# Performance work log

Measured on AMD Instinct MI355X. Metric: run time of the kernel, lower is better.

Reference implementation:

```python
"""Hybrid decoder trunk: DEPTH layers, each with sandwich-normalised parallel token mixers followed by a sandwich-normalised SwiGLU FFN.

Three token mixers read the same RMS-normalised input through one combined input projection:
  A) multi-head latent attention (low-rank q / kv latents, decoupled shared rotary key),
  B) short gated depthwise convolution y = B * conv3(C * x_in),
  C) forgetting attention (softmax logits plus cumulative log forget-gate bias).
Each branch is projected to D_MODEL, the branches are merged with per-channel sigmoid gates
computed from the input, then one output projection. 16 learned meta tokens are prepended
before layer 0 and removed at the end.

Inputs : x (BATCH, SEQ, D_MODEL) float32 plus per-layer parameters (leading DEPTH axis).
Output : (BATCH, SEQ, D_MODEL).
"""
import jax, jax.numpy as jnp
from jax import lax
import numpy as np

D_MODEL = 2048
BATCH = 4
SEQ = 2048
DEPTH = 4

N_META = 16
BLOCK = 128
EPS = 1e-6
NEG_INF = -1e30
ROPE_THETA = 10000.0
MLA_HEADS = 8
MLA_Q_RANK = 512
MLA_KV_RANK = 512
MLA_NOPE = 128
MLA_ROPE = 64
MLA_V = 128
CONV_WIDTH = 1024
CONV_K = 3
FOX_HEADS = 8
FOX_HEAD_DIM = 128
FORGET_BIAS_MEAN = 2.0
N_BRANCH = 3
BRANCH_WIDTH = 1024
D_FF = -(-8 * D_MODEL // (3 * 256)) * 256
FOX_WIDTH = FOX_HEADS * FOX_HEAD_DIM
IN_SPLITS = (MLA_Q_RANK, MLA_KV_RANK, MLA_ROPE,
             CONV_WIDTH, CONV_WIDTH, CONV_WIDTH,
             FOX_WIDTH, FOX_WIDTH, FOX_WIDTH, FOX_HEADS,
             N_BRANCH * D_MODEL)
D_IN = sum(IN_SPLITS)


def _split_points():
    return [int(v) for v in np.cumsum(IN_SPLITS)[:-1]]


def rms_norm(x, g):
    xf = x.astype(jnp.float32)
    y = xf * lax.rsqrt(jnp.mean(xf * xf, axis=-1, keepdims=True) + EPS) * g.astype(jnp.float32)
    return y.astype(x.dtype)


def rope_tables(length):
    inv_freq = 1.0 / (ROPE_THETA ** (jnp.arange(0, MLA_ROPE, 2, dtype=jnp.float32) / MLA_ROPE))
    ang = jnp.arange(length, dtype=jnp.float32)[:, None] * inv_freq[None, :]
    return jnp.cos(ang)[:, None, :], jnp.sin(ang)[:, None, :]


def apply_rope(x, cos, sin):
    xf = x.astype(jnp.float32)
    x1, x2 = xf[..., : MLA_ROPE // 2], xf[..., MLA_ROPE // 2:]
    return jnp.concatenate([x1 * cos - x2 * sin, x1 * sin + x2 * cos], axis=-1).astype(x.dtype)


def to_heads(t, n_heads):
    b, l, _ = t.shape
    return t.reshape(b, l, n_heads, -1).transpose(0, 2, 1, 3)


def blocked_causal_attention(q, k, v, scale, decay=None):
    """Causal softmax attention swept over 128-query blocks.
    q, k: (B, H, L, dk); v: (B, H, L, dv); decay: optional (B, H, L) float32 cumulative
    log forget gates c, adding c[t] - c[s] to logit[t, s].
    The sequence is front-padded so real tokens start on a block boundary and the
    meta tokens form a leading partial block; padded keys are masked."""
    b, h, l, _ = q.shape
    pad = (-l) % BLOCK
    padw = ((0, 0), (0, 0), (pad, 0), (0, 0))
    qp, kp, vp = jnp.pad(q, padw), jnp.pad(k, padw), jnp.pad(v, padw)
    lp = l + pad
    nb = lp // BLOCK
    kpos = jnp.arange(lp)
    key_ok = kpos >= pad
    q_blocks = qp.reshape(b, h, nb, BLOCK, -1).transpose(2, 0, 1, 3, 4)
    dp = None if decay is None else jnp.pad(decay, ((0, 0), (0, 0), (pad, 0)))

    def attend(qi, i, di):
        s = jnp.einsum('bhqd,bhkd->bhqk', qi, kp, preferred_element_type=jnp.float32) * scale
        if di is not None:
            s = s + (di[..., :, None] - dp[:, :, None, :])
        qpos = i * BLOCK + jnp.arange(BLOCK)
        mask = (kpos[None, :] <= qpos[:, None]) & key_ok[None, :]
        p = jax.nn.softmax(jnp.where(mask, s, NEG_INF), axis=-1).astype(vp.dtype)
        return jnp.einsum('bhqk,bhkd->bhqd', p, vp)

    idx = jnp.arange(nb)
    if decay is None:
        out = lax.map(lambda a: attend(a[0], a[1], None), (q_blocks, idx))
    else:
        d_blocks = dp.reshape(b, h, nb, BLOCK).transpose(2, 0, 1, 3)
        out = lax.map(lambda a: attend(a[0], a[1], a[2]), (q_blocks, idx, d_blocks))
    out = out.transpose(1, 2, 0, 3, 4).reshape(b, h, lp, -1)
    return out[:, :, pad:]


def hybrid_mixer(h, w_in, b_forget, g_q_lat, g_kv_lat, w_uq, w_ukv, conv_w, w_branch, w_out, cos, sin):
    b, l, _ = h.shape
    proj = h @ w_in
    (c_q, c_kv, k_pe, conv_b, conv_c, conv_x,
     f_q, f_k, f_v, f_logit, gate_logit) = jnp.split(proj, _split_points(), axis=-1)

    q = (rms_norm(c_q, g_q_lat) @ w_uq).reshape(b, l, MLA_HEADS, MLA_NOPE + MLA_ROPE)
    q_nope, q_pe = q[..., :MLA_NOPE], apply_rope(q[..., MLA_NOPE:], cos, sin)
    kv = (rms_norm(c_kv, g_kv_lat) @ w_ukv).reshape(b, l, MLA_HEADS, MLA_NOPE + MLA_V)
    k_nope, v_a = kv[..., :MLA_NOPE], kv[..., MLA_NOPE:]
    k_pe = apply_rope(k_pe[:, :, None, :], cos, sin)
    q_a = jnp.concatenate([q_nope, q_pe], axis=-1)
    k_a = jnp.concatenate([k_nope, jnp.broadcast_to(k_pe, (b, l, MLA_HEADS, MLA_ROPE))], axis=-1)
    o_a = blocked_causal_attention(q_a.transpose(0, 2, 1, 3), k_a.transpose(0, 2, 1, 3),
                                   v_a.transpose(0, 2, 1, 3), (MLA_NOPE + MLA_ROPE) ** -0.5)
    o_a = o_a.transpose(0, 2, 1, 3).reshape(b, l, MLA_HEADS * MLA_V)

    u = conv_c * conv_x
    u = lax.conv_general_dilated(u, conv_w[:, None, :].astype(u.dtype), window_strides=(1,),
                                 padding=[(CONV_K - 1, 0)], dimension_numbers=('NWC', 'WIO', 'NWC'),
                                 feature_group_count=CONV_WIDTH)
    o_b = conv_b * u

    log_f = jax.nn.log_sigmoid(f_logit.astype(jnp.float32) + b_forget.astype(jnp.float32))
    c = jnp.cumsum(log_f, axis=1).transpose(0, 2, 1)
    o_c = blocked_causal_attention(to_heads(f_q, FOX_HEADS), to_heads(f_k, FOX_HEADS),
                                   to_heads(f_v, FOX_HEADS), FOX_HEAD_DIM ** -0.5, decay=c)
    o_c = o_c.transpose(0, 2, 1, 3).reshape(b, l, FOX_WIDTH)

    o = jnp.stack([o_a, o_b, o_c], axis=2)
    y = jnp.einsum('blnw,nwd->blnd', o, w_branch)
    gates = jax.nn.sigmoid(gate_logit.astype(jnp.float32)).astype(h.dtype).reshape(b, l, N_BRANCH, D_MODEL)
    merged = jnp.sum(gates * y, axis=2)
    return merged @ w_out


def swiglu(h, w_ffn_in, w_ffn_out):
    g, u = jnp.split(h @ w_ffn_in, 2, axis=-1)
    return (jax.nn.silu(g) * u) @ w_ffn_out


def setup_inputs(seed: int = 0) -> dict:
    key = jax.random.key(seed)
    ks = jax.random.split(key, 18)
    f32 = jnp.float32

    def dense(k, shape, fan_in):
        return jax.random.normal(k, shape, f32) * fan_in ** -0.5

    def gain(k, shape):
        return 1.0 + 0.05 * jax.random.normal(k, shape, f32)

    return {
        "x": jax.random.normal(ks[0], (BATCH, SEQ, D_MODEL), f32),
        "meta": jax.random.normal(ks[1], (N_META, D_MODEL), f32),
        "w_in": dense(ks[2], (DEPTH, D_MODEL, D_IN), D_MODEL),
        "b_forget": FORGET_BIAS_MEAN + 0.1 * jax.random.normal(ks[3], (DEPTH, FOX_HEADS), f32),
        "g_q_lat": gain(ks[4], (DEPTH, MLA_Q_RANK)),
        "g_kv_lat": gain(ks[5], (DEPTH, MLA_KV_RANK)),
        "w_uq": dense(ks[6], (DEPTH, MLA_Q_RANK, MLA_HEADS * (MLA_NOPE + MLA_ROPE)), MLA_Q_RANK),
        "w_ukv": dense(ks[7], (DEPTH, MLA_KV_RANK, MLA_HEADS * (MLA_NOPE + MLA_V)), MLA_KV_RANK),
        "conv_w": dense(ks[8], (DEPTH, CONV_K, CONV_WIDTH), CONV_K),
        "w_branch": dense(ks[9], (DEPTH, N_BRANCH, BRANCH_WIDTH, D_MODEL), BRANCH_WIDTH),
        "w_out": dense(ks[10], (DEPTH, D_MODEL, D_MODEL), D_MODEL),
        "w_ffn_in": dense(ks[11], (DEPTH, D_MODEL, 2 * D_FF), D_MODEL),
        "w_ffn_out": dense(ks[12], (DEPTH, D_FF, D_MODEL), D_FF),
        "g_mix_pre": gain(ks[13], (DEPTH, D_MODEL)),
        "g_mix_post": gain(ks[14], (DEPTH, D_MODEL)),
        "g_ffn_pre": gain(ks[15], (DEPTH, D_MODEL)),
        "g_ffn_post": gain(ks[16], (DEPTH, D_MODEL)),
    }


def reference(x, meta, w_in, b_forget, g_q_lat, g_kv_lat, w_uq, w_ukv, conv_w, w_branch, w_out,
              w_ffn_in, w_ffn_out, g_mix_pre, g_mix_post, g_ffn_pre, g_ffn_post):
    b, s, _ = x.shape
    length = N_META + s
    h = jnp.concatenate([jnp.broadcast_to(meta[None].astype(x.dtype), (b, N_META, D_MODEL)), x], axis=1)
    cos, sin = rope_tables(length)
    for layer in range(DEPTH):
        hn = rms_norm(h, g_mix_pre[layer])
        mix = hybrid_mixer(hn, w_in[layer], b_forget[layer], g_q_lat[layer], g_kv_lat[layer],
                           w_uq[layer], w_ukv[layer], conv_w[layer], w_branch[layer], w_out[layer], cos, sin)
        h = h + rms_norm(mix, g_mix_post[layer])
        hn = rms_norm(h, g_ffn_pre[layer])
        h = h + rms_norm(swiglu(hn, w_ffn_in[layer], w_ffn_out[layer]), g_ffn_post[layer])
    return h[:, N_META:]
```

## Files before the change

### kernel.hip

```cpp
#include <hip/hip_runtime.h>
#include <cstdio>
#include <cstdint>

#ifndef MK_ONE_LAUNCH
#define MK_ONE_LAUNCH 1
#endif
#ifndef FAST_GEMM
#define FAST_GEMM 1
#endif
#ifndef FAST_ATTN
#define FAST_ATTN 1
#endif

#define GAS __attribute__((address_space(1)))
#define LAS __attribute__((address_space(3)))
typedef unsigned short bf16_t;
typedef short bf16x8 __attribute__((ext_vector_type(8)));
typedef float f32x4 __attribute__((ext_vector_type(4)));
typedef float f32x2 __attribute__((ext_vector_type(2)));
typedef unsigned u32x4 __attribute__((ext_vector_type(4)));
typedef unsigned u32x2 __attribute__((ext_vector_type(2)));
typedef __bf16 bf16x2_t __attribute__((ext_vector_type(2)));

constexpr int DM = 2048, NBATCH = 4, SEQ = 2048, DEPTH = 4, NMETA = 16, LSEQ = SEQ + NMETA;
// ... 8 lines not shown

constexpr size_t al256(size_t x) { return (x + 255) & ~(size_t)255; }
constexpr size_t WS_CTL = 0, CTL_ZERO_BYTES = 1u << 20;
constexpr size_t SZ_W1 = (size_t)N1 * DM * 2, SZ_WUQ = (size_t)1536 * 512 * 2, SZ_WUKV = (size_t)2048 * 512 * 2, SZ_WBR = (size_t)DM * 3072 * 2,
                 SZ_WOUT = (size_t)DM * DM * 2, SZ_WF1 = (size_t)2 * DFF * DM * 2, SZ_WF2 = (size_t)DM * DFF * 2;
constexpr size_t WO_W1 = 0, WO_WUQ = WO_W1 + SZ_W1, WO_WUKV = WO_WUQ + SZ_WUQ, WO_WBR = WO_WUKV + SZ_WUKV, WO_WOUT = WO_WBR + SZ_WBR,
                 WO_WF1 = WO_WOUT + SZ_WOUT, WO_WF2 = WO_WF1 + SZ_WF1, W_LAYER = WO_WF2 + SZ_WF2;
constexpr size_t WS_W = CTL_ZERO_BYTES;
constexpr size_t WS_H = al256(WS_W + DEPTH * W_LAYER);
constexpr size_t WS_HN = al256(WS_H + (size_t)MP * DM * 4);
constexpr size_t WS_PROJ = al256(WS_HN + (size_t)MP * DM * 2);
constexpr size_t WS_MISC = al256(WS_PROJ + (size_t)MP * N1 * 2);
constexpr size_t WS_CQN = al256(WS_MISC + (size_t)MP * 128 * 4);
constexpr size_t WS_CKVN = al256(WS_CQN + (size_t)MP * 512 * 2);
constexpr size_t WS_QA = al256(WS_CKVN + (size_t)MP * 512 * 2);
constexpr size_t WS_KA = al256(WS_QA + (size_t)MP * 1536 * 2);
constexpr size_t WS_VA = al256(WS_KA + (size_t)MP * 1536 * 2);
constexpr size_t WS_CB = al256(WS_VA + (size_t)MP * 1024 * 2);
constexpr size_t WS_OCAT = al256(WS_CB + (size_t)32 * CBLD * 4);
constexpr size_t WS_MIXF = al256(WS_OCAT + (size_t)MP * 3072 * 2);
constexpr size_t WS_MERGED = al256(WS_MIXF + (size_t)MP * DM * 4);
constexpr size_t WS_ACT = al256(WS_MERGED + (size_t)MP * DM * 2);
constexpr size_t WS_ROPE = al256(WS_ACT + (size_t)MP * DFF * 2);
constexpr size_t WS_END = al256(WS_ROPE + (size_t)LSEQ * 32 * 2 * 4);

constexpr int NWAVES = 8, NTHREADS = NWAVES * 64;
constexpr int LDS_BYTES = 147456;
constexpr int RING_BYTES = 131072, MISC_OFF = RING_BYTES + 320;
constexpr int NPHASES = 1 + 10 * DEPTH;

__device__ __forceinline__ unsigned cvtpk(float lo, float hi) { f32x2 v = {lo, hi}; bf16x2_t b = __builtin_convertvector(v, bf16x2_t); return __builtin_bit_cast(unsigned, b); }
__device__ __forceinline__ float bf2f(unsigned short u) { return __uint_as_float((unsigned)u << 16); }
__device__ __forceinline__ float bflo(unsigned w) { return __uint_as_float(w << 16); }
__device__ __forceinline__ float bfhi(unsigned w) { return __uint_as_float(w & 0xffff0000u); }
__device__ __forceinline__ float wave_sum(float v) {
#pragma unroll
    for (int o = 1; o < 64; o <<= 1) v += __shfl_xor(v, o);
    return v;
}
__device__ __forceinline__ float wave_max(float v) {
#pragma unroll
    for (int o = 1; o < 64; o <<= 1) v = fmaxf(v, __shfl_xor(v, o));
    return v;
}
__device__ __forceinline__ float sigmoidf_(float x) { return __builtin_amdgcn_rcpf(1.0f + __builtin_amdgcn_exp2f(-1.4426950408889634f * x)); }
__device__ __forceinline__ int row_of(int b, int t) { return t < NMETA ? MREAL + t : b * SEQ + t - NMETA; }
__device__ __forceinline__ int t_of(int r) { return r < MREAL ? NMETA + (r & (SEQ - 1)) : ((r - MREAL) & (NMETA - 1)); }
#define LDS_WAIT() asm volatile("s_waitcnt lgkmcnt(0)" ::: "memory")
#define VM_WAIT() asm volatile("s_waitcnt vmcnt(0)" ::: "memory")

#define XB_TMO      128
// ... 74 lines not shown
    }
};
struct SchedG2 {
    const char* Akv; const char* Bkv; const char* Aq; const char* Bq; int G, c;
    __device__ __forceinline__ bool next(int i, Unit& u) const {
        int L = i * G + c; if (L >= NPM * 14) return false;
        if (L < NPM * 8) { tile_decode(L, NPM, 8, u.pm, u.pn); u.tag = 0; u.A = Akv + (size_t)u.pm * 256 * 1024; u.B = Bkv + (size_t)u.pn * 256 * 1024; }
        else { L -= NPM * 8; tile_decode(L, NPM, 6, u.pm, u.pn); u.tag = 1; u.A = Aq + (size_t)u.pm * 256 * 1024; u.B = Bq + (size_t)u.pn * 256 * 1024; }
        return true;
    }
};
struct SchedG3 {
    const char* A; const char* B; int G, c;
    __device__ __forceinline__ bool next(int i, Unit& u) const {
        const int br = i % 3, L = (i / 3) * G + c; if (L >= NPM * 8) return false;
        tile_decode(L, NPM, 8, u.pm, u.pn); u.tag = br;
        u.A = A + ((size_t)u.pm * 256 * 3072 + br * 1024) * 2; u.B = B + ((size_t)u.pn * 256 * 3072 + br * 1024) * 2; return true;
    }
};

__device__ __forceinline__ void st_bf4(bf16_t* p, f32x4 v) { u32x2 w; w.x = cvtpk(v[0], v[1]); w.y = cvtpk(v[2], v[3]); *(u32x2*)p = w; }
struct EpiG1 {
    static constexpr bool CHAIN = false;
    bf16_t* proj; float* misc;
    __device__ __forceinline__ void operator()(int, int row, int pn, int cj, f32x4& lo, f32x4& hi) const {
        if (pn >= PC_GATE / 256) {
#pragma unroll
            for (int e = 0; e < 4; ++e) { lo[e] = fmaxf(sigmoidf_(lo[e]), 7.888609052210118e-31f); hi[e] = fmaxf(sigmoidf_(hi[e]), 7.888609052210118e-31f); }
        }
        bf16_t* p = proj + (size_t)row * N1 + pn * 256 + cj;
        st_bf4(p, lo); st_bf4(p + 128, hi);
        if (pn == PC_MISC / 256) *(f32x4*)(misc + (size_t)row * 128 + cj) = lo;
    }
};
struct EpiG2 {
    static constexpr bool CHAIN = false;
    bf16_t* qa; bf16_t* ka; bf16_t* va; const float* rope;
    __device__ __forceinline__ void qcols(int row, int col, f32x4 v) const {
        const int h = col / HQK, j = col - h * HQK;
        if (j >= 128) {
            const int i0 = (j - 128) >> 1; const float* rp = rope + ((size_t)t_of(row) * 32 + i0) * 2;
            const f32x4 cs = *(const f32x4*)rp;
            v = (f32x4){v[0] * cs[0] - v[1] * cs[1], v[0] * cs[1] + v[1] * cs[0], v[2] * cs[2] - v[3] * cs[3], v[2] * cs[3] + v[3] * cs[2]};
        }
        st_bf4(qa + (size_t)row * 1536 + col, v);
    }
    __device__ __forceinline__ void operator()(int tag, int row, int pn, int cj, f32x4& lo, f32x4& hi) const {
        if (tag == 0) { st_bf4(ka + (size_t)row * 1536 + pn * HQK + cj, lo); st_bf4(va + (size_t)row * 1024 + pn * 128 + cj, hi); }
// ... 3 lines not shown
struct EpiG3 {
    static constexpr bool CHAIN = true;
    const bf16_t* proj; bf16_t* merged;
    __device__ __forceinline__ void one(int tag, int row, int col, f32x4& v) const {
        const bf16_t* gp = proj + (size_t)row * N1 + PC_GATE + tag * DM + col;
        const u32x2 g = *(const u32x2*)gp;
        f32x4 f = {bflo(g.x), bfhi(g.x), bflo(g.y), bfhi(g.y)};
        if (tag < 2) { const u32x2 gn = *(const u32x2*)(gp + DM);
            f = (f32x4){f[0] * __builtin_amdgcn_rcpf(bflo(gn.x)), f[1] * __builtin_amdgcn_rcpf(bfhi(gn.x)), f[2] * __builtin_amdgcn_rcpf(bflo(gn.y)), f[3] * __builtin_amdgcn_rcpf(bfhi(gn.y))}; }
        v = v * f;
        if (tag == 2) st_bf4(merged + (size_t)row * DM + col, v);
    }
    __device__ __forceinline__ void operator()(int tag, int row, int pn, int cj, f32x4& lo, f32x4& hi) const { one(tag, row, pn * 256 + cj, lo); one(tag, row, pn * 256 + 128 + cj, hi); }
};
struct EpiF32 {
    static constexpr bool CHAIN = false;
    float* out;
    __device__ __forceinline__ void operator()(int, int row, int pn, int cj, f32x4& lo, f32x4& hi) const {
        float* p = out + (size_t)row * DM + pn * 256 + cj; *(f32x4*)p = lo; *(f32x4*)(p + 128) = hi;
    }
};
struct EpiG5 {
    static constexpr bool CHAIN = false;
    bf16_t* act;
    __device__ __forceinline__ void operator()(int, int row, int pn, int cj, f32x4& lo, f32x4& hi) const {
        f32x4 v;
#pragma unroll
        for (int e = 0; e < 4; ++e) v[e] = lo[e] * sigmoidf_(lo[e]) * hi[e];
        st_bf4(act + (size_t)row * DFF + pn * 128 + cj, v);
    }
};

template <class EF, class Sched>
__device__ __forceinline__ void gemm_simple(int K, int lda, int ldb, const Sched& S, const EF& E) {
    const int tid = threadIdx.x, wid = tid >> 6, lane = tid & 63, wr = wid >> 2, q = wid & 3, fr = lane & 15, fq = lane >> 4;
    Unit u;
#pragma unroll 1
    for (int i = 0; S.next(i, u); ++i) {
        const bf16_t* Ab = (const bf16_t*)u.A; const bf16_t* Bb = (const bf16_t*)u.B;
#pragma unroll 1
        for (int rb = 0; rb < 8; ++rb) {
            const int rloc = wr * 128 + rb * 16 + fr;
            f32x4 acc[4] = {};
            static_assert(!EF::CHAIN, "gemm_simple: no chained epilogues");
            const bf16_t* ap = Ab + (size_t)rloc * lda + fq * 8;
            const bf16_t* bp[4];
#pragma unroll
            for (int n = 0; n < 4; ++n) bp[n] = Bb + (size_t)((n >> 1) * 128 + q * 32 + (n & 1) * 16 + fr) * ldb + fq * 8;
// ... 162 lines not shown
        if (n < PC_GATE) return 4160 + (n - PC_FQ);
        return 7240 + (n - PC_GATE);
    }
    if (kind == 1) {
        const int h = n / HQK, j = n - h * HQK; if (j < 128) return n; const int p = j - 128; return h * HQK + 128 + (p >> 1) + 32 * (p & 1);
    }
    if (kind == 2) {
        const int tl = n >> 8, j = n & 255; return j < 128 ? tl * 128 + j : DFF + tl * 128 + (j - 128);
    }
    return n;
}
__device__ __forceinline__ void transpose_item(const float* W, int Nsrc, bf16_t* WT, int ldd, int koff, int kind, LAS float* scr, int kb, int nb, int lane) {
    const int k0 = 64 * kb, n0 = 32 * nb; const int sc = perm_col(kind, n0 + (lane & 31));
#pragma unroll 8
    for (int i = 0; i < 32; ++i) { const int kk = 2 * i + (lane >> 5); scr[kk * 33 + (lane & 31)] = sc >= 0 ? W[(size_t)(k0 + kk) * Nsrc + sc] : 0.f; }
    LDS_WAIT(); asm volatile("" ::: "memory");
    const int c = lane & 7;
#pragma unroll
    for (int j = 0; j < 4; ++j) { const int n = (lane >> 3) + 8 * j; const LAS float* s = scr + (8 * c) * 33 + n;
        u32x4 o; o.x = cvtpk(s[0 * 33], s[1 * 33]); o.y = cvtpk(s[2 * 33], s[3 * 33]); o.z = cvtpk(s[4 * 33], s[5 * 33]); o.w = cvtpk(s[6 * 33], s[7 * 33]);
        *(u32x4*)(WT + (size_t)(n0 + n) * ldd + koff + k0 + 8 * c) = o; }
    LDS_WAIT(); asm volatile("" ::: "memory");
}
struct Ins { const float *x, *meta, *w_in, *b_forget, *g_q, *g_kv, *w_uq, *w_ukv, *conv_w, *w_branch, *w_out, *w_f1, *w_f2, *g_mix_pre, *g_mix_post, *g_ffn_pre, *g_ffn_post; };

__device__ __forceinline__ void sincos_d(double x, float& c, float& s) {
    const double k = __builtin_rint(x * 0.63661977236758134308);
    const double r = (x - k * 1.57079632679489655800e+00) - k * 6.12323399573676603587e-17;
    const double r2 = r * r;
    double sp = -1.0 / 1307674368000.0; sp = sp * r2 + 1.0 / 6227020800.0; sp = sp * r2 - 1.0 / 39916800.0; sp = sp * r2 + 1.0 / 362880.0; sp = sp * r2 - 1.0 / 5040.0; sp = sp * r2 + 1.0 / 120.0; sp = sp * r2 - 1.0 / 6.0; sp = sp * r2 + 1.0; sp *= r;
    double cp = 1.0 / 20922789888000.0; cp = cp * r2 - 1.0 / 87178291200.0; cp = cp * r2 + 1.0 / 479001600.0; cp = cp * r2 - 1.0 / 3628800.0; cp = cp * r2 + 1.0 / 40320.0; cp = cp * r2 - 1.0 / 720.0; cp = cp * r2 + 1.0 / 24.0; cp = cp * r2 - 0.5; cp = cp * r2 + 1.0;
    const int qd = (int)((long long)k & 3);
    const double cc = (qd == 0) ? cp : (qd == 1) ? -sp : (qd == 2) ? -cp : sp;
    const double ss = (qd == 0) ? sp : (qd == 1) ? cp : (qd == 2) ? -sp : -cp;
    c = (float)cc; s = (float)ss;
}

constexpr int IT_W1 = 32 * (N1 / 32), IT_WUQ = 8 * 48, IT_WUKV = 8 * 64, IT_WBR = 16 * 64, IT_WOUT = 32 * 64, IT_WF1 = 32 * (2 * DFF / 32), IT_WF2 = (DFF / 64) * 64;
constexpr int IT_LAYER = IT_W1 + IT_WUQ + IT_WUKV + 3 * IT_WBR + IT_WOUT + IT_WF1 + IT_WF2;

__device__ __forceinline__ void p0_weights(const Ins& in, unsigned char* ws, LAS unsigned char* lds, int gw, int NGW, int wave, int lane) {
    LAS float* scr = (LAS float*)(lds + wave * 16384);
#pragma unroll 1
    for (int it = gw; it < DEPTH * IT_LAYER; it += NGW) {
        const int l = it / IT_LAYER; int r = it - l * IT_LAYER;
        unsigned char* wl = ws + WS_W + (size_t)l * W_LAYER;
        if (r < IT_W1) { const int nbk = N1 / 32; transpose_item(in.w_in + (size_t)l * DM * DIN, DIN, (bf16_t*)(wl + WO_W1), DM, 0, 0, scr, r / nbk, r % nbk, lane); continue; } r -= IT_W1;
        if (r < IT_WUQ) { transpose_item(in.w_uq + (size_t)l * 512 * 1536, 1536, (bf16_t*)(wl + WO_WUQ), 512, 0, 1, scr, r / 48, r % 48, lane); continue; } r -= IT_WUQ;
        if (r < IT_WUKV) { transpose_item(in.w_ukv + (size_t)l * 512 * 2048, 2048, (bf16_t*)(wl + WO_WUKV), 512, 0, 3, scr, r / 64, r % 64, lane); continue; } r -= IT_WUKV;
        if (r < 3 * IT_WBR) { const int br = r / IT_WBR; r -= br * IT_WBR;
            transpose_item(in.w_branch + ((size_t)l * 3 + br) * 1024 * DM, DM, (bf16_t*)(wl + WO_WBR), 3072, br * 1024, 3, scr, r / 64, r % 64, lane); continue; } r -= 3 * IT_WBR;
        if (r < IT_WOUT) { transpose_item(in.w_out + (size_t)l * DM * DM, DM, (bf16_t*)(wl + WO_WOUT), DM, 0, 3, scr, r / 64, r % 64, lane); continue; } r -= IT_WOUT;
        if (r < IT_WF1) { const int nbk = 2 * DFF / 32; transpose_item(in.w_f1 + (size_t)l * DM * 2 * DFF, 2 * DFF, (bf16_t*)(wl + WO_WF1), DM, 0, 2, scr, r / nbk, r % nbk, lane); continue; } r -= IT_WF1;
        transpose_item(in.w_f2 + (size_t)l * DFF * DM, DM, (bf16_t*)(wl + WO_WF2), DFF, 0, 3, scr, r / 64, r % 64, lane);
    }
}
__device__ __forceinline__ void p0_rope(float* rope, int gtid, int ngt) {
    for (int idx = gtid; idx < LSEQ * 32; idx += ngt) {
        const int t = idx >> 5, i = idx & 31;
        double pwd = 1.0; for (int e = 0; e < i; ++e) pwd *= 1.3335214321633240;
        const float pw = (float)pwd;
        const float inv = 1.0f / pw;
        const float ang = (float)t * inv;
        float c, s; sincos_d((double)ang, c, s);
        rope[idx * 2] = c; rope[idx * 2 + 1] = s;
    }
}

__device__ __forceinline__ void t_norm(int mode, bool last, const Ins& in, float* H, const float* MIX, bf16_t* HN, float* out, const float* gpost, const float* gpre, int gw, int NGW, int lane) {
    asm volatile("" : "+v"(lane));
#pragma unroll 1
    for (int r = gw; r < MTOK; r += NGW) {
        f32x4 v[8];
        if (mode == 0) {
            const float* src = r < MREAL ? in.x + (size_t)r * DM : in.meta + (size_t)(r - MREAL) * DM;
#pragma unroll
            for (int j = 0; j < 8; ++j) v[j] = *(const f32x4*)(src + 256 * j + 4 * lane);
        } else {
            f32x4 m[8]; float ss = 0.f;
#pragma unroll
            for (int j = 0; j < 8; ++j) { m[j] = *(const f32x4*)(MIX + (size_t)r * DM + 256 * j + 4 * lane); ss += (m[j][0] * m[j][0] + m[j][1] * m[j][1]) + (m[j][2] * m[j][2] + m[j][3] * m[j][3]); }
            const float rstd = 1.0f / sqrtf(wave_sum(ss) * (1.0f / DM) + EPS);
#pragma unroll
            for (int j = 0; j < 8; ++j) { const f32x4 g = *(const f32x4*)(gpost + 256 * j + 4 * lane); const f32x4 hb = *(const f32x4*)(H + (size_t)r * DM + 256 * j + 4 * lane); v[j] = hb + (m[j] * rstd) * g; }
        }
        if (last) {
            if (r < MREAL) {
#pragma unroll
                for (int j = 0; j < 8; ++j) *(f32x4*)(out + (size_t)r * DM + 256 * j + 4 * lane) = v[j];
            }
            continue;
        }
        float ss = 0.f;
#pragma unroll
        for (int j = 0; j < 8; ++j) { *(f32x4*)(H + (size_t)r * DM + 256 * j + 4 * lane) = v[j]; ss += (v[j][0] * v[j][0] + v[j][1] * v[j][1]) + (v[j][2] * v[j][2] + v[j][3] * v[j][3]); }
        const float rstd = 1.0f / sqrtf(wave_sum(ss) * (1.0f / DM) + EPS);
#pragma unroll
        for (int j = 0; j < 8; ++j) { const f32x4 g = *(const f32x4*)(gpre + 256 * j + 4 * lane); const f32x4 y = (v[j] * rstd) * g; st_bf4(HN + (size_t)r * DM + 256 * j + 4 * lane, y); }
    }
}

__device__ __forceinline__ void t1_phase(int l, const Ins& in, const bf16_t* PROJ, const float* MISC, bf16_t* CQN, bf16_t* CKVN, bf16_t* KA, bf16_t* OCAT, float* CB, const float* rope, LAS float* scr, int gw, int NGW, int lane) {
    asm volatile("" : "+v"(lane));
    if (gw < 32) {
        const int b = gw >> 3, h = gw & 7; const float bias = in.b_forget[l * NH + h];
        {
            float x[33];
#pragma unroll
            for (int c = 0; c < 33; ++c) { const int t = c * 64 + lane; x[c] = t < LSEQ ? MISC[(size_t)row_of(b, t) * 128 + 64 + h] + bias : 0.f; }
#pragma unroll
            for (int c = 0; c < 33; ++c) scr[c * 64 + lane] = x[c];
        }
        LDS_WAIT(); asm volatile("" ::: "memory");
        float carry = 0.f;
#pragma unroll 1
        for (int c = 0; c < 33; ++c) { const int t = c * 64 + lane; const float xv = scr[c * 64 + lane];
            float lf = fminf(xv, 0.f) - log1pf(expf(-fabsf(xv))); if (t >= LSEQ) lf = 0.f;
#pragma unroll
            for (int o = 1; o < 64; o <<= 1) { const float y = __shfl_up(lf, o); if (lane >= o) lf += y; }
            lf += carry; carry = __shfl(lf, 63);
            if (t < LSEQ) CB[gw * CBLD + t] = lf; }
// ... 347 lines not shown
            B.O = OCAT + r0 * 3072 + 2048 + h * 128; B.P0 = 64 + qf * 256;
            int tl = threadIdx.x; asm volatile("" : "+v"(tl));
            fa::Seam<128> S; fa::fa_prime<128, true>(tl, B, N1, N1, N1, lds, S, -11.313708498984761f);
            fa::fa_block<128, true>(tl, B, B, N1, N1, N1, 3072, lds, S, 0.08838834764831845f, -11.313708498984761f);
        }
    }
}

struct Args { const float* in[17]; float* out; unsigned char* ws; int ph_lo, ph_hi; };
__global__ void __launch_bounds__(NTHREADS, 2) fwd(Args args) {
    extern __shared__ __attribute__((aligned(16))) unsigned char lds_raw[];
    LAS unsigned char* lds = (LAS unsigned char*)lds_raw;
    volatile LAS unsigned* MISCW = (volatile LAS unsigned*)(lds + MISC_OFF);
    const int tid = threadIdx.x, lane = tid & 63, wave = __builtin_amdgcn_readfirstlane(tid >> 6);
    const int G = gridDim.x, bid = blockIdx.x;
    const int gw = bid * NWAVES + wave, NGW = G * NWAVES;
    const int vcu = (G % 8 == 0) ? (bid % 8) * (G / 8) + bid / 8 : bid;
    unsigned char* ws = args.ws;
    Ins in; in.x = args.in[0]; in.meta = args.in[1]; in.w_in = args.in[2]; in.b_forget = args.in[3]; in.g_q = args.in[4]; in.g_kv = args.in[5]; in.w_uq = args.in[6]; in.w_ukv = args.in[7];
    in.conv_w = args.in[8]; in.w_branch = args.in[9]; in.w_out = args.in[10]; in.w_f1 = args.in[11]; in.w_f2 = args.in[12]; in.g_mix_pre = args.in[13]; in.g_mix_post = args.in[14]; in.g_ffn_pre = args.in[15]; in.g_ffn_post = args.in[16];
    float* H = (float*)(ws + WS_H); bf16_t* HN = (bf16_t*)(ws + WS_HN); bf16_t* PROJ = (bf16_t*)(ws + WS_PROJ); float* MISC = (float*)(ws + WS_MISC);
    bf16_t* CQN = (bf16_t*)(ws + WS_CQN); bf16_t* CKVN = (bf16_t*)(ws + WS_CKVN); bf16_t* QA = (bf16_t*)(ws + WS_QA); bf16_t* KA = (bf16_t*)(ws + WS_KA); bf16_t* VA = (bf16_t*)(ws + WS_VA);
    float* CB = (float*)(ws + WS_CB); bf16_t* OCAT = (bf16_t*)(ws + WS_OCAT); float* MIXF = (float*)(ws + WS_MIXF); bf16_t* MERGED = (bf16_t*)(ws + WS_MERGED); bf16_t* ACT = (bf16_t*)(ws + WS_ACT);
    float* ROPE = (float*)(ws + WS_ROPE);

    for (int u = tid; u < (LDS_BYTES - RING_BYTES) / 4; u += NTHREADS) ((LAS unsigned*)(lds + RING_BYTES))[u] = 0u;
    __syncthreads();
    const int lo = args.ph_lo, hi = args.ph_hi;
    XcdBarrier bar; bar.bar = (unsigned*)(ws + WS_CTL) + 4096; bar.x = 0; bar.st = nullptr;
    if (hi - lo > 1) bar = xcd_barrier_post((unsigned*)(ws + WS_CTL) + 4096, MISCW + 8);
#ifndef SKIPMASK
#define SKIPMASK 0
#endif
#ifndef REPMASK
#define REPMASK 0
#endif
#define REP(k) for (int rep_ = 0; rep_ < 1 + ((REPMASK >> ((k) == 0 ? 0 : 1 + ((k) - 1) % 10)) & 1); ++rep_)
#define IN(k) (lo <= (k) && (k) < hi && !((SKIPMASK >> ((k) == 0 ? 0 : 1 + ((k) - 1) % 10)) & 1))
#define SEAM(k) do { if (IN(k) && IN((k) + 1)) xcd_barrier(bar); } while (0)

    if (IN(0)) REP(0) {
        if (rep_) xcd_barrier(bar);
        p0_weights(in, ws, lds, gw, NGW, wave, lane);
        p0_rope(ROPE, bid * NTHREADS + tid, G * NTHREADS);
        t_norm(0, false, in, H, nullptr, HN, nullptr, nullptr, in.g_mix_pre, gw, NGW, lane);
    }
    SEAM(0);
#pragma unroll 1
    for (int l = 0; l < DEPTH; ++l) {
        const int pb = 1 + 10 * l;
        const unsigned char* wl = ws + WS_W + (size_t)l * W_LAYER;
        if (IN(pb + 0)) REP(pb + 0) {
            if (rep_) xcd_barrier(bar);
            SchedPlain S{(const char*)HN, (const char*)(wl + WO_W1), DM, DM, N1T, G, bid}; EpiG1 E{PROJ, MISC};
            run_gemm(lds, DM, DM, DM, S, E);
            skinny_gemm(lds, HN + (size_t)MREAL * DM, DM, (const bf16_t*)(wl + WO_W1), DM, DM, N1 / 32, 1, 0, E, G, bid);
        }
        SEAM(pb + 0);
        if (IN(pb + 1)) REP(pb + 1) { if (rep_) xcd_barrier(bar); t1_phase(l, in, PROJ, MISC, CQN, CKVN, KA, OCAT, CB, ROPE, (LAS float*)(lds + wave * 16384), gw, NGW, lane); }
        SEAM(pb + 1);
        if (IN(pb + 2)) REP(pb + 2) {
            if (rep_) xcd_barrier(bar);
            SchedG2 S{(const char*)CKVN, (const char*)(wl + WO_WUKV), (const char*)CQN, (const char*)(wl + WO_WUQ), G, bid}; EpiG2 E{QA, KA, VA, ROPE};
            run_gemm(lds, 512, 512, 512, S, E);
            skinny_gemm(lds, CKVN + (size_t)MREAL * 512, 512, (const bf16_t*)(wl + WO_WUKV), 512, 512, 2048 / 32, 1, 0, E, G, bid);
            skinny_gemm(lds, CQN + (size_t)MREAL * 512, 512, (const bf16_t*)(wl + WO_WUQ), 512, 512, 1536 / 32, 1, 1, E, G, bid);
        }
        SEAM(pb + 2);
        if (IN(pb + 3)) REP(pb + 3) {
            if (rep_) xcd_barrier(bar);
#if FAST_ATTN
            attn_fast((char*)lds_raw, PROJ, QA, KA, VA, CB, OCAT, vcu, G);
            attn_naive(lds, PROJ, QA, KA, VA, CB, OCAT, NMETA, 1, gw, NGW, wave, lane);
#else
            attn_naive(lds, PROJ, QA, KA, VA, CB, OCAT, LSEQ, NBATCH, gw, NGW, wave, lane);
#endif
        }
        SEAM(pb + 3);
        if (IN(pb + 4)) REP(pb + 4) {
            if (rep_) xcd_barrier(bar);
            SchedG3 S{(const char*)OCAT, (const char*)(wl + WO_WBR), G, bid}; EpiG3 E{PROJ, MERGED};
            run_gemm(lds, 1024, 3072, 3072, S, E);
            skinny_gemm(lds, OCAT + (size_t)MREAL * 3072, 3072, (const bf16_t*)(wl + WO_WBR), 3072, 1024, DM / 32, 3, 0, E, G, bid);
        }
        SEAM(pb + 4);
        if (IN(pb + 5)) REP(pb + 5) {
            if (rep_) xcd_barrier(bar);
            SchedPlain S{(const char*)MERGED, (const char*)(wl + WO_WOUT), DM, DM, 8, G, bid}; EpiF32 E{MIXF};
            run_gemm(lds, DM, DM, DM, S, E);
            skinny_gemm(lds, MERGED + (size_t)MREAL * DM, DM, (const bf16_t*)(wl + WO_WOUT), DM, DM, DM / 32, 1, 0, E, G, bid);
        }
        SEAM(pb + 5);
        if (IN(pb + 6)) t_norm(1, false, in, H, MIXF, HN, nullptr, in.g_mix_post + l * DM, in.g_ffn_pre + l * DM, gw, NGW, lane);
        SEAM(pb + 6);
        if (IN(pb + 7)) REP(pb + 7) {
            if (rep_) xcd_barrier(bar);
            SchedPlain S{(const char*)HN, (const char*)(wl + WO_WF1), DM, DM, 2 * DFF / 256, G, bid}; EpiG5 E{ACT};
            run_gemm(lds, DM, DM, DM, S, E);
            skinny_gemm(lds, HN + (size_t)MREAL * DM, DM, (const bf16_t*)(wl + WO_WF1), DM, DM, 2 * DFF / 32, 1, 0, E, G, bid);
        }
        SEAM(pb + 7);
        if (IN(pb + 8)) REP(pb + 8) {
            if (rep_) xcd_barrier(bar);
            SchedPlain S{(const char*)ACT, (const char*)(wl + WO_WF2), DFF, DFF, 8, G, bid}; EpiF32 E{MIXF};
            run_gemm(lds, DFF, DFF, DFF, S, E);
            skinny_gemm(lds, ACT + (size_t)MREAL * DFF, DFF, (const bf16_t*)(wl + WO_WF2), DFF, DFF, DM / 32, 1, 0, E, G, bid);
        }
        SEAM(pb + 8);
        if (IN(pb + 9)) t_norm(1, l == DEPTH - 1, in, H, MIXF, HN, args.out, in.g_ffn_post + l * DM, in.g_mix_pre + (l + 1 < DEPTH ? l + 1 : 0) * DM, gw, NGW, lane);
        SEAM(pb + 9);
    }
#undef IN
#undef SEAM
}

extern "C" void kernel_launch(void* const* d_in, const int* in_sizes, int n_in, void* d_out, int out_size, void* d_ws, size_t ws_size, hipStream_t stream) {
    static int grid = 0;
    if (grid == 0) {
        if (n_in != 17 || out_size != MREAL * DM || ws_size < WS_END) { fprintf(stderr, "kernel_launch: unexpected shapes: n_in %d out %d ws %zu (need %zu)\n", n_in, out_size, ws_size, (size_t)WS_END); grid = -1; return; }
        int dev = 0, cus = 0, per_cu = 0;
        if (hipGetDevice(&dev) != hipSuccess || hipDeviceGetAttribute(&cus, hipDeviceAttributeMultiprocessorCount, dev) != hipSuccess) { grid = -1; return; }
        if (hipFuncSetAttribute((const void*)fwd, hipFuncAttributeMaxDynamicSharedMemorySize, LDS_BYTES) != hipSuccess) { fprintf(stderr, "kernel_launch: hipFuncSetAttribute failed\n"); grid = -1; return; }
        if (hipOccupancyMaxActiveBlocksPerMultiprocessor(&per_cu, (const void*)fwd, NTHREADS, LDS_BYTES) != hipSuccess || per_cu < 1) fprintf(stderr, "kernel_launch: occupancy query says %d\n", per_cu);
        (void)hipGetLastError();
        grid = cus;
    }
    if (grid < 0) return;
    (void)hipMemsetAsync((char*)d_ws + WS_CTL, 0, CTL_ZERO_BYTES, stream);
    Args a{};
    for (int i = 0; i < 17; ++i) a.in[i] = (const float*)d_in[i];
    a.out = (float*)d_out; a.ws = (unsigned char*)d_ws;
#if MK_ONE_LAUNCH
// ... 7 lines not shown
```

Baseline: 6.674 ms.

## Defer RMS-norm scaling to GEMM epilogues, prefetch rows and weight-transpose tiles

```diff
diff --git a/kernel.hip b/kernel.hip
--- a/kernel.hip
+++ b/kernel.hip
@@ -54,11 +54,12 @@
 constexpr size_t WS_MERGED = al256(WS_MIXF + (size_t)MP * DM * 4);
 constexpr size_t WS_ACT = al256(WS_MERGED + (size_t)MP * DM * 2);
 constexpr size_t WS_ROPE = al256(WS_ACT + (size_t)MP * DFF * 2);
-constexpr size_t WS_END = al256(WS_ROPE + (size_t)LSEQ * 32 * 2 * 4);
+constexpr size_t WS_RSTD = al256(WS_ROPE + (size_t)LSEQ * 32 * 2 * 4);
+constexpr size_t WS_END = al256(WS_RSTD + (size_t)MP * 4);
 
 constexpr int NWAVES = 8, NTHREADS = NWAVES * 64;
 constexpr int LDS_BYTES = 147456;
-constexpr int RING_BYTES = 131072, MISC_OFF = RING_BYTES + 320;
+constexpr int RING_BYTES = 131072, MISC_OFF = LDS_BYTES - 256;
 constexpr int NPHASES = 1 + 10 * DEPTH;
 
 __device__ __forceinline__ unsigned cvtpk(float lo, float hi) { f32x2 v = {lo, hi}; bf16x2_t b = __builtin_convertvector(v, bf16x2_t); return __builtin_bit_cast(unsigned, b); }
@@ -179,8 +180,9 @@
 __device__ __forceinline__ void st_bf4(bf16_t* p, f32x4 v) { u32x2 w; w.x = cvtpk(v[0], v[1]); w.y = cvtpk(v[2], v[3]); *(u32x2*)p = w; }
 struct EpiG1 {
     static constexpr bool CHAIN = false;
-    bf16_t* proj; float* misc;
+    bf16_t* proj; float* misc; const float* rstd;
     __device__ __forceinline__ void operator()(int, int row, int pn, int cj, f32x4& lo, f32x4& hi) const {
+        const float rs = rstd[row]; lo = lo * rs; hi = hi * rs;
         if (pn >= PC_GATE / 256) {
 #pragma unroll
             for (int e = 0; e < 4; ++e) { lo[e] = fmaxf(sigmoidf_(lo[e]), 7.888609052210118e-31f); hi[e] = fmaxf(sigmoidf_(hi[e]), 7.888609052210118e-31f); }
@@ -230,8 +232,9 @@
 };
 struct EpiG5 {
     static constexpr bool CHAIN = false;
-    bf16_t* act;
+    bf16_t* act; const float* rstd;
     __device__ __forceinline__ void operator()(int, int row, int pn, int cj, f32x4& lo, f32x4& hi) const {
+        const float rs = rstd[row]; lo = lo * rs; hi = hi * rs;
         f32x4 v;
 #pragma unroll
         for (int e = 0; e < 4; ++e) v[e] = lo[e] * sigmoidf_(lo[e]) * hi[e];
@@ -440,6 +443,20 @@
         *(u32x4*)(WT + (size_t)(n0 + n) * ldd + koff + k0 + 8 * c) = o; }
     LDS_WAIT(); asm volatile("" ::: "memory");
 }
+__device__ __forceinline__ void transpose_item64(const float* W, int Nsrc, bf16_t* WT, int ldd, int koff, int kind, LAS float* scr, int kb, int nb, int lane) {
+    const int k0 = 64 * kb, n0 = 64 * nb, n4 = (lane & 15) * 4; const int sc = perm_col(kind, n0 + n4);
+#pragma unroll 8
+    for (int i = 0; i < 16; ++i) { const int kk = 4 * i + (lane >> 4);
+        const f32x4 v = sc >= 0 ? *(const f32x4*)(W + (size_t)(k0 + kk) * Nsrc + sc) : (f32x4){0.f, 0.f, 0.f, 0.f};
+        LAS float* d = scr + kk * 65 + n4; d[0] = v[0]; d[1] = v[1]; d[2] = v[2]; d[3] = v[3]; }
+    LDS_WAIT(); asm volatile("" ::: "memory");
+    const int c = lane & 7;
+#pragma unroll
+    for (int j = 0; j < 8; ++j) { const int n = (lane >> 3) + 8 * j; const LAS float* s = scr + (8 * c) * 65 + n;
+        u32x4 o; o.x = cvtpk(s[0 * 65], s[1 * 65]); o.y = cvtpk(s[2 * 65], s[3 * 65]); o.z = cvtpk(s[4 * 65], s[5 * 65]); o.w = cvtpk(s[6 * 65], s[7 * 65]);
+        *(u32x4*)(WT + (size_t)(n0 + n) * ldd + koff + k0 + 8 * c) = o; }
+    LDS_WAIT(); asm volatile("" ::: "memory");
+}
 struct Ins { const float *x, *meta, *w_in, *b_forget, *g_q, *g_kv, *w_uq, *w_ukv, *conv_w, *w_branch, *w_out, *w_f1, *w_f2, *g_mix_pre, *g_mix_post, *g_ffn_pre, *g_ffn_post; };
 
 __device__ __forceinline__ void sincos_d(double x, float& c, float& s) {
@@ -454,24 +471,56 @@
     c = (float)cc; s = (float)ss;
 }
 
-constexpr int IT_W1 = 32 * (N1 / 32), IT_WUQ = 8 * 48, IT_WUKV = 8 * 64, IT_WBR = 16 * 64, IT_WOUT = 32 * 64, IT_WF1 = 32 * (2 * DFF / 32), IT_WF2 = (DFF / 64) * 64;
+constexpr int IT_W1 = 32 * (N1 / 64), IT_WUQ = 8 * 48, IT_WUKV = 8 * 32, IT_WBR = 16 * 32, IT_WOUT = 32 * 32, IT_WF1 = 32 * (2 * DFF / 64), IT_WF2 = (DFF / 64) * 32;
 constexpr int IT_LAYER = IT_W1 + IT_WUQ + IT_WUKV + 3 * IT_WBR + IT_WOUT + IT_WF1 + IT_WF2;
 
+struct TItem { const float* src; bf16_t* dst; int nsrc, ldd; };
+__device__ __forceinline__ TItem titem(const float* W, int Nsrc, bf16_t* WT, int ldd, int koff, int kind, int kb, int nb, int lane) {
+    const int k0 = 64 * kb, n0 = 64 * nb, n4 = (lane & 15) * 4; const int sc = perm_col(kind, n0 + n4);
+    TItem t; t.src = sc >= 0 ? W + (size_t)(k0 + (lane >> 4)) * Nsrc + sc : nullptr; t.dst = WT + (size_t)(n0 + (lane >> 3)) * ldd + koff + k0 + 8 * (lane & 7); t.nsrc = Nsrc; t.ldd = ldd; return t;
+}
+__device__ __forceinline__ TItem p0_decode(const Ins& in, unsigned char* ws, int it, int lane) {
+    constexpr int ITL = IT_LAYER - IT_WUQ;
+    const int l = it / ITL; int r = it - l * ITL;
+    unsigned char* wl = ws + WS_W + (size_t)l * W_LAYER;
+    if (r < IT_W1) { const int nbk = N1 / 64; return titem(in.w_in + (size_t)l * DM * DIN, DIN, (bf16_t*)(wl + WO_W1), DM, 0, 0, r / nbk, r % nbk, lane); } r -= IT_W1;
+    if (r < IT_WUKV) return titem(in.w_ukv + (size_t)l * 512 * 2048, 2048, (bf16_t*)(wl + WO_WUKV), 512, 0, 3, r / 32, r % 32, lane); r -= IT_WUKV;
+    if (r < 3 * IT_WBR) { const int br = r / IT_WBR; r -= br * IT_WBR; return titem(in.w_branch + ((size_t)l * 3 + br) * 1024 * DM, DM, (bf16_t*)(wl + WO_WBR), 3072, br * 1024, 3, r / 32, r % 32, lane); } r -= 3 * IT_WBR;
+    if (r < IT_WOUT) return titem(in.w_out + (size_t)l * DM * DM, DM, (bf16_t*)(wl + WO_WOUT), DM, 0, 3, r / 32, r % 32, lane); r -= IT_WOUT;
+    if (r < IT_WF1) { const int nbk = 2 * DFF / 64; return titem(in.w_f1 + (size_t)l * DM * 2 * DFF, 2 * DFF, (bf16_t*)(wl + WO_WF1), DM, 0, 2, r / nbk, r % nbk, lane); } r -= IT_WF1;
+    return titem(in.w_f2 + (size_t)l * DFF * DM, DM, (bf16_t*)(wl + WO_WF2), DFF, 0, 3, r / 32, r % 32, lane);
+}
+__device__ __forceinline__ void titem_load(const TItem& t, f32x4 (&v)[16]) {
+#pragma unroll
+    for (int i = 0; i < 16; ++i) v[i] = t.src ? *(const f32x4*)(t.src + (size_t)(4 * i) * t.nsrc) : (f32x4){0.f, 0.f, 0.f, 0.f};
+}
 __device__ __forceinline__ void p0_weights(const Ins& in, unsigned char* ws, LAS unsigned char* lds, int gw, int NGW, int wave, int lane) {
-    LAS float* scr = (LAS float*)(lds + wave * 16384);
-#pragma unroll 1
-    for (int it = gw; it < DEPTH * IT_LAYER; it += NGW) {
-        const int l = it / IT_LAYER; int r = it - l * IT_LAYER;
-        unsigned char* wl = ws + WS_W + (size_t)l * W_LAYER;
-        if (r < IT_W1) { const int nbk = N1 / 32; transpose_item(in.w_in + (size_t)l * DM * DIN, DIN, (bf16_t*)(wl + WO_W1), DM, 0, 0, scr, r / nbk, r % nbk, lane); continue; } r -= IT_W1;
-        if (r < IT_WUQ) { transpose_item(in.w_uq + (size_t)l * 512 * 1536, 1536, (bf16_t*)(wl + WO_WUQ), 512, 0, 1, scr, r / 48, r % 48, lane); continue; } r -= IT_WUQ;
-        if (r < IT_WUKV) { transpose_item(in.w_ukv + (size_t)l * 512 * 2048, 2048, (bf16_t*)(wl + WO_WUKV), 512, 0, 3, scr, r / 64, r % 64, lane); continue; } r -= IT_WUKV;
-        if (r < 3 * IT_WBR) { const int br = r / IT_WBR; r -= br * IT_WBR;
-            transpose_item(in.w_branch + ((size_t)l * 3 + br) * 1024 * DM, DM, (bf16_t*)(wl + WO_WBR), 3072, br * 1024, 3, scr, r / 64, r % 64, lane); continue; } r -= 3 * IT_WBR;
-        if (r < IT_WOUT) { transpose_item(in.w_out + (size_t)l * DM * DM, DM, (bf16_t*)(wl + WO_WOUT), DM, 0, 3, scr, r / 64, r % 64, lane); continue; } r -= IT_WOUT;
-        if (r < IT_WF1) { const int nbk = 2 * DFF / 32; transpose_item(in.w_f1 + (size_t)l * DM * 2 * DFF, 2 * DFF, (bf16_t*)(wl + WO_WF1), DM, 0, 2, scr, r / nbk, r % nbk, lane); continue; } r -= IT_WF1;
-        transpose_item(in.w_f2 + (size_t)l * DFF * DM, DM, (bf16_t*)(wl + WO_WF2), DFF, 0, 3, scr, r / 64, r % 64, lane);
-    }
+    LAS float* scr = (LAS float*)(lds + wave * 16640);
+    constexpr int NIT = DEPTH * (IT_LAYER - IT_WUQ);
+    if (gw < NIT) {
+        TItem cur = p0_decode(in, ws, gw, lane); f32x4 vc[16]; titem_load(cur, vc);
+#pragma unroll 1
+        for (int it = gw; it < NIT; it += NGW) {
+            const int itn = it + NGW < NIT ? it + NGW : it;
+            const TItem nxt = p0_decode(in, ws, itn, lane); f32x4 vn[16]; titem_load(nxt, vn);
+            const int n4 = (lane & 15) * 4;
+#pragma unroll
+            for (int i = 0; i < 16; ++i) { LAS float* d = scr + (4 * i + (lane >> 4)) * 65 + n4; d[0] = vc[i][0]; d[1] = vc[i][1]; d[2] = vc[i][2]; d[3] = vc[i][3]; }
+            LDS_WAIT(); asm volatile("" ::: "memory");
+            const int c = lane & 7;
+#pragma unroll
+            for (int j = 0; j < 8; ++j) { const LAS float* s = scr + (8 * c) * 65 + (lane >> 3) + 8 * j;
+                u32x4 o; o.x = cvtpk(s[0 * 65], s[1 * 65]); o.y = cvtpk(s[2 * 65], s[3 * 65]); o.z = cvtpk(s[4 * 65], s[5 * 65]); o.w = cvtpk(s[6 * 65], s[7 * 65]);
+                *(u32x4*)(cur.dst + (size_t)(8 * j) * cur.ldd) = o; }
+            LDS_WAIT(); asm volatile("" ::: "memory");
+            cur = nxt;
+#pragma unroll
+            for (int i = 0; i < 16; ++i) vc[i] = vn[i];
+        }
+    }
+#pragma unroll 1
+    for (int it = gw; it < DEPTH * IT_WUQ; it += NGW) { const int l = it / IT_WUQ, r = it - l * IT_WUQ;
+        transpose_item(in.w_uq + (size_t)l * 512 * 1536, 1536, (bf16_t*)(ws + WS_W + (size_t)l * W_LAYER + WO_WUQ), 512, 0, 1, scr, r / 48, r % 48, lane); }
 }
 __device__ __forceinline__ void p0_rope(float* rope, int gtid, int ngt) {
     for (int idx = gtid; idx < LSEQ * 32; idx += ngt) {
@@ -485,36 +534,56 @@
     }
 }
 
-__device__ __forceinline__ void t_norm(int mode, bool last, const Ins& in, float* H, const float* MIX, bf16_t* HN, float* out, const float* gpost, const float* gpre, int gw, int NGW, int lane) {
+struct TRow { f32x4 m[8]; f32x4 h[8]; };
+__device__ __forceinline__ void t_load(TRow& R, int mode, int r, const Ins& in, const float* H, const float* MIX, int lane) {
+    if (mode == 0) {
+        const float* src = r < MREAL ? in.x + (size_t)r * DM : in.meta + (size_t)(r - MREAL) * DM;
+#pragma unroll
+        for (int j = 0; j < 8; ++j) R.h[j] = *(const f32x4*)(src + 256 * j + 4 * lane);
+    } else {
+#pragma unroll
+        for (int j = 0; j < 8; ++j) { R.m[j] = *(const f32x4*)(MIX + (size_t)r * DM + 256 * j + 4 * lane); R.h[j] = *(const f32x4*)(H + (size_t)r * DM + 256 * j + 4 * lane); }
+    }
+}
+__device__ __forceinline__ void t_norm(int mode, bool last, const Ins& in, const float* H, float* Hout, const float* MIX, bf16_t* HB, float* RSTD, float* out, const float* gpost, const float* gpre, int gw, int NGW, int lane) {
     asm volatile("" : "+v"(lane));
+    if (gw >= MTOK) return;
+    TRow cur; t_load(cur, mode, gw, in, H, MIX, lane);
 #pragma unroll 1
     for (int r = gw; r < MTOK; r += NGW) {
+        TRow nxt; const int rn = r + NGW < MTOK ? r + NGW : r;
+        t_load(nxt, mode, rn, in, H, MIX, lane);
         f32x4 v[8];
         if (mode == 0) {
-            const float* src = r < MREAL ? in.x + (size_t)r * DM : in.meta + (size_t)(r - MREAL) * DM;
-#pragma unroll
-            for (int j = 0; j < 8; ++j) v[j] = *(const f32x4*)(src + 256 * j + 4 * lane);
+#pragma unroll
+            for (int j = 0; j < 8; ++j) v[j] = cur.h[j];
         } else {
-            f32x4 m[8]; float ss = 0.f;
-#pragma unroll
-            for (int j = 0; j < 8; ++j) { m[j] = *(const f32x4*)(MIX + (size_t)r * DM + 256 * j + 4 * lane); ss += (m[j][0] * m[j][0] + m[j][1] * m[j][1]) + (m[j][2] * m[j][2] + m[j][3] * m[j][3]); }
+            float ss = 0.f;
+#pragma unroll
+            for (int j = 0; j < 8; ++j) ss += (cur.m[j][0] * cur.m[j][0] + cur.m[j][1] * cur.m[j][1]) + (cur.m[j][2] * cur.m[j][2] + cur.m[j][3] * cur.m[j][3]);
             const float rstd = 1.0f / sqrtf(wave_sum(ss) * (1.0f / DM) + EPS);
 #pragma unroll
-            for (int j = 0; j < 8; ++j) { const f32x4 g = *(const f32x4*)(gpost + 256 * j + 4 * lane); const f32x4 hb = *(const f32x4*)(H + (size_t)r * DM + 256 * j + 4 * lane); v[j] = hb + (m[j] * rstd) * g; }
+            for (int j = 0; j < 8; ++j) { const f32x4 g = *(const f32x4*)(gpost + 256 * j + 4 * lane); v[j] = cur.h[j] + (cur.m[j] * rstd) * g; }
         }
         if (last) {
             if (r < MREAL) {
 #pragma unroll
                 for (int j = 0; j < 8; ++j) *(f32x4*)(out + (size_t)r * DM + 256 * j + 4 * lane) = v[j];
             }
-            continue;
-        }
-        float ss = 0.f;
-#pragma unroll
-        for (int j = 0; j < 8; ++j) { *(f32x4*)(H + (size_t)r * DM + 256 * j + 4 * lane) = v[j]; ss += (v[j][0] * v[j][0] + v[j][1] * v[j][1]) + (v[j][2] * v[j][2] + v[j][3] * v[j][3]); }
-        const float rstd = 1.0f / sqrtf(wave_sum(ss) * (1.0f / DM) + EPS);
-#pragma unroll
-        for (int j = 0; j < 8; ++j) { const f32x4 g = *(const f32x4*)(gpre + 256 * j + 4 * lane); const f32x4 y = (v[j] * rstd) * g; st_bf4(HN + (size_t)r * DM + 256 * j + 4 * lane, y); }
+        } else {
+            float ss = 0.f;
+#pragma unroll
+            for (int j = 0; j < 8; ++j) { if (mode != 0) *(f32x4*)(Hout + (size_t)r * DM + 256 * j + 4 * lane) = v[j];
+                const f32x4 g = *(const f32x4*)(gpre + 256 * j + 4 * lane); st_bf4(HB + (size_t)r * DM + 256 * j + 4 * lane, v[j] * g);
+                ss += (v[j][0] * v[j][0] + v[j][1] * v[j][1]) + (v[j][2] * v[j][2] + v[j][3] * v[j][3]); }
+            if (mode == 0) {
+#pragma unroll
+                for (int j = 0; j < 8; ++j) *(f32x4*)(Hout + (size_t)r * DM + 256 * j + 4 * lane) = v[j];
+            }
+            const float rstd = 1.0f / sqrtf(wave_sum(ss) * (1.0f / DM) + EPS);
+            if (lane == 0) RSTD[r] = rstd;
+        }
+        cur = nxt;
     }
 }
 
@@ -908,7 +977,7 @@
     float* H = (float*)(ws + WS_H); bf16_t* HN = (bf16_t*)(ws + WS_HN); bf16_t* PROJ = (bf16_t*)(ws + WS_PROJ); float* MISC = (float*)(ws + WS_MISC);
     bf16_t* CQN = (bf16_t*)(ws + WS_CQN); bf16_t* CKVN = (bf16_t*)(ws + WS_CKVN); bf16_t* QA = (bf16_t*)(ws + WS_QA); bf16_t* KA = (bf16_t*)(ws + WS_KA); bf16_t* VA = (bf16_t*)(ws + WS_VA);
     float* CB = (float*)(ws + WS_CB); bf16_t* OCAT = (bf16_t*)(ws + WS_OCAT); float* MIXF = (float*)(ws + WS_MIXF); bf16_t* MERGED = (bf16_t*)(ws + WS_MERGED); bf16_t* ACT = (bf16_t*)(ws + WS_ACT);
-    float* ROPE = (float*)(ws + WS_ROPE);
+    float* ROPE = (float*)(ws + WS_ROPE); float* RSTD = (float*)(ws + WS_RSTD);
 
     for (int u = tid; u < (LDS_BYTES - RING_BYTES) / 4; u += NTHREADS) ((LAS unsigned*)(lds + RING_BYTES))[u] = 0u;
     __syncthreads();
@@ -929,7 +998,7 @@
         if (rep_) xcd_barrier(bar);
         p0_weights(in, ws, lds, gw, NGW, wave, lane);
         p0_rope(ROPE, bid * NTHREADS + tid, G * NTHREADS);
-        t_norm(0, false, in, H, nullptr, HN, nullptr, nullptr, in.g_mix_pre, gw, NGW, lane);
+        t_norm(0, false, in, H, H, nullptr, HN, RSTD, nullptr, nullptr, in.g_mix_pre, gw, NGW, lane);
     }
     SEAM(0);
 #pragma unroll 1
@@ -938,7 +1007,7 @@
         const unsigned char* wl = ws + WS_W + (size_t)l * W_LAYER;
         if (IN(pb + 0)) REP(pb + 0) {
             if (rep_) xcd_barrier(bar);
-            SchedPlain S{(const char*)HN, (const char*)(wl + WO_W1), DM, DM, N1T, G, bid}; EpiG1 E{PROJ, MISC};
+            SchedPlain S{(const char*)HN, (const char*)(wl + WO_W1), DM, DM, N1T, G, bid}; EpiG1 E{PROJ, MISC, RSTD};
             run_gemm(lds, DM, DM, DM, S, E);
             skinny_gemm(lds, HN + (size_t)MREAL * DM, DM, (const bf16_t*)(wl + WO_W1), DM, DM, N1 / 32, 1, 0, E, G, bid);
         }
@@ -977,11 +1046,12 @@
             skinny_gemm(lds, MERGED + (size_t)MREAL * DM, DM, (const bf16_t*)(wl + WO_WOUT), DM, DM, DM / 32, 1, 0, E, G, bid);
         }
         SEAM(pb + 5);
-        if (IN(pb + 6)) t_norm(1, false, in, H, MIXF, HN, nullptr, in.g_mix_post + l * DM, in.g_ffn_pre + l * DM, gw, NGW, lane);
+        if (IN(pb + 6)) REP(pb + 6) { const bool dry = (REPMASK >> 7 & 1) && rep_ == 0; if (rep_) xcd_barrier(bar);
+            t_norm(1, false, in, H, dry ? (float*)ACT : H, MIXF, dry ? PROJ : HN, dry ? MISC : RSTD, nullptr, in.g_mix_post + l * DM, in.g_ffn_pre + l * DM, gw, NGW, lane); }
         SEAM(pb + 6);
         if (IN(pb + 7)) REP(pb + 7) {
             if (rep_) xcd_barrier(bar);
-            SchedPlain S{(const char*)HN, (const char*)(wl + WO_WF1), DM, DM, 2 * DFF / 256, G, bid}; EpiG5 E{ACT};
+            SchedPlain S{(const char*)HN, (const char*)(wl + WO_WF1), DM, DM, 2 * DFF / 256, G, bid}; EpiG5 E{ACT, RSTD};
             run_gemm(lds, DM, DM, DM, S, E);
             skinny_gemm(lds, HN + (size_t)MREAL * DM, DM, (const bf16_t*)(wl + WO_WF1), DM, DM, 2 * DFF / 32, 1, 0, E, G, bid);
         }
@@ -993,7 +1063,8 @@
             skinny_gemm(lds, ACT + (size_t)MREAL * DFF, DFF, (const bf16_t*)(wl + WO_WF2), DFF, DFF, DM / 32, 1, 0, E, G, bid);
         }
         SEAM(pb + 8);
-        if (IN(pb + 9)) t_norm(1, l == DEPTH - 1, in, H, MIXF, HN, args.out, in.g_ffn_post + l * DM, in.g_mix_pre + (l + 1 < DEPTH ? l + 1 : 0) * DM, gw, NGW, lane);
+        if (IN(pb + 9)) REP(pb + 9) { const bool dry = (REPMASK >> 10 & 1) && rep_ == 0; if (rep_) xcd_barrier(bar);
+            t_norm(1, l == DEPTH - 1, in, H, dry ? (float*)ACT : H, MIXF, dry ? PROJ : HN, dry ? MISC : RSTD, dry ? (float*)ACT : args.out, in.g_ffn_post + l * DM, in.g_mix_pre + (l + 1 < DEPTH ? l + 1 : 0) * DM, gw, NGW, lane); }
         SEAM(pb + 9);
     }
 #undef IN
```

New measurement: 6.471 ms. 3.0% less time.
